# Optimization experiments

Measured on AMD Instinct MI355X. Metric: run time of the kernel, lower is better.

## Reference

```python
import math
import jax
import jax.numpy as jnp
from jax import lax
import numpy as np

D_MODEL = 1024
BATCH = 16
SEQ = 256
DEPTH = 2
DEC_BATCH = 4
DEC_SEQ = 1024
PAST_LEN = 256

GRID_W = 64
D_MIX = 1024
Q_BLK = 128
ROPE_BASE = 10000.0
NORM_EPS = 1e-6
NEG_INF = -1e30
F32 = jnp.float32
W_A = 256
H_A = 4
N_A = 64
LORA_W = 64
LORA_A = 64
GN_EPS = 64e-5
W_B = 256
H_B = 4
KV_B = 2
G_B = 2
HD_B = 64
WINDOW = 128
W_C = 256
NB_C = 4
BS_C = 64
CONV_W = 4
C_RG = 8.0
W_D = 256
H_D = 4
DQ_D = 32
HD_D = 64

PROJ_SIZES = (W_A, W_A, W_A, LORA_W, LORA_A, W_A,
              H_B * HD_B, KV_B * HD_B, KV_B * HD_B, W_B,
              W_C, W_C,
              H_D * 2 * DQ_D, H_D * 2 * DQ_D, H_D * HD_D, W_D)
P_TOTAL = 3456


def split_cols(p):
    idx = np.cumsum(PROJ_SIZES)[:-1].tolist()
    return jnp.split(p, idx, axis=-1)


def rms_norm(x, g, eps=NORM_EPS):
    xf = x.astype(F32)
    y = xf * lax.rsqrt(jnp.mean(jnp.square(xf), -1, keepdims=True) + eps)
    return (y * g.astype(F32)).astype(x.dtype)


def grid_positions(n_tok):
    rows = n_tok // GRID_W
    row = jnp.repeat(jnp.arange(rows), GRID_W).astype(F32)
    col = jnp.tile(jnp.arange(GRID_W), rows).astype(F32)
    return row, col


def rope_1d(x, pos):
    d = x.shape[-1]
    inv = ROPE_BASE ** (-jnp.arange(0, d, 2, dtype=F32) / d)
    ang = pos[:, None] * inv[None]
    shape = (1, x.shape[1]) + (1,) * (x.ndim - 3) + (d // 2,)
    cos = jnp.cos(ang).reshape(shape)
    sin = jnp.sin(ang).reshape(shape)
    xf = x.astype(F32)
    x1, x2 = xf[..., :d // 2], xf[..., d // 2:]
    return jnp.concatenate([x1 * cos - x2 * sin, x1 * sin + x2 * cos], -1).astype(x.dtype)


def rope_2d(x, row, col):
    h = x.shape[-1] // 2
    return jnp.concatenate([rope_1d(x[..., :h], row), rope_1d(x[..., h:], col)], -1)


def over_query_blocks(fn, q):
    b, t = q.shape[:2]
    nb = t // Q_BLK
    qb = jnp.moveaxis(q.reshape((b, nb, Q_BLK) + q.shape[2:]), 1, 0)
    out = lax.map(lambda a: fn(a[0], a[1]), (jnp.arange(nb), qb))
    return jnp.moveaxis(out, 0, 1).reshape((b, t) + out.shape[3:])


def wkv7_scan(r, w, k, v, kk, a, s0, reverse):
    def step(s, inp):
        r_t, w_t, k_t, v_t, kk_t, a_t = inp
        sa = jnp.einsum('bhij,bhj->bhi', s, -kk_t)
        s = (s * w_t[:, :, None, :] + sa[..., None] * (kk_t * a_t)[:, :, None, :]
             + v_t[..., None] * k_t[:, :, None, :])
        return s, jnp.einsum('bhij,bhj->bhi', s, r_t)
    xs = tuple(jnp.moveaxis(z.astype(F32), 1, 0) for z in (r, w, k, v, kk, a))
    s_fin, y = lax.scan(step, s0.astype(F32), xs, reverse=reverse)
    return s_fin, jnp.moveaxis(y, 0, 1)


def rwkv_branch(r, k, v, wd, ad, lp, s0):
    b, t = r.shape[:2]
    heads = lambda z: z.reshape(b, t, H_A, N_A)
    kk = heads(k * lp['rwkv_k_k']).astype(F32)
    kk = kk * lax.rsqrt(jnp.sum(kk * kk, -1, keepdims=True) + 1e-12)
    wd_t = jnp.tanh(wd)
    ys, finals = [], []
    for d, rev in enumerate((False, True)):
        w_log = -jax.nn.softplus(-(lp['rwkv_w0'][d] + wd_t @ lp['rwkv_w_up'][d]).astype(F32)) - 0.5
        decay = jnp.exp(-jnp.exp(w_log))
        a = jax.nn.sigmoid((lp['rwkv_a0'][d] + ad @ lp['rwkv_a_up'][d]).astype(F32))
        k_d = k.astype(F32) * (1.0 + (a - 1.0) * lp['rwkv_k_a'].astype(F32))
        s_fin, y = wkv7_scan(heads(r), heads(decay), heads(k_d), heads(v), kk, heads(a), s0[:, d], rev)
        ys.append(y)
        finals.append(s_fin)
    y = ys[0] + ys[1]
    mu = jnp.mean(y, -1, keepdims=True)
    var = jnp.mean(jnp.square(y - mu), -1, keepdims=True)
    y = ((y - mu) * lax.rsqrt(var + GN_EPS)).reshape(b, t, W_A) * lp['rwkv_gn_g'].astype(F32) + lp['rwkv_gn_b'].astype(F32)
    bonus = jnp.sum(heads(r).astype(F32) * heads(k).astype(F32) * lp['rwkv_r_k'].astype(F32), -1, keepdims=True) * heads(v).astype(F32)
    y = y + bonus.reshape(b, t, W_A)
    return y.astype(r.dtype), jnp.stack(finals, 1)


def sink_gqa_block(qj, key_sets, sink):
    scale = HD_B ** -0.5
    logits = []
    for k, v, m in key_sets:
        s = jnp.einsum('bqhgd,bkhd->bhgqk', qj, k).astype(F32) * scale
        if m is not None:
            s = jnp.where(m, s, NEG_INF)
        logits.append(s)
    b, q = qj.shape[:2]
    sink_l = jnp.broadcast_to(sink.astype(F32).reshape(1, KV_B, G_B, 1, 1), (b, KV_B, G_B, q, 1))
    p = jax.nn.softmax(jnp.concatenate(logits + [sink_l], -1), -1)
    out, off = None, 0
    for k, v, m in key_sets:
        n = k.shape[1]
        o = jnp.einsum('bhgqk,bkhd->bqhgd', p[..., off:off + n].astype(v.dtype), v)
        out = o if out is None else out + o
        off += n
    return out


def window_latent(q, k, v, ck, cv, sink):
    t = q.shape[1]
    pad = ((0, 0), (Q_BLK, Q_BLK), (0, 0), (0, 0))
    kp = jnp.pad(k, pad)
    vp = jnp.pad(v, pad)

    def blk(j, qj):
        kj = lax.dynamic_slice_in_dim(kp, j * Q_BLK, 3 * Q_BLK, axis=1)
        vj = lax.dynamic_slice_in_dim(vp, j * Q_BLK, 3 * Q_BLK, axis=1)
        qpos = j * Q_BLK + jnp.arange(Q_BLK)
        kpos = (j - 1) * Q_BLK + jnp.arange(3 * Q_BLK)
        valid = (jnp.abs(kpos[None] - qpos[:, None]) <= WINDOW) & (kpos[None] >= 0) & (kpos[None] < t)
        return sink_gqa_block(qj, [(kj, vj, valid), (ck, cv, None)], sink)
    return over_query_blocks(blk, q)


def conv_centred(x, w, bias):
    t = x.shape[1]
    xp = jnp.pad(x, ((0, 0), (CONV_W // 2, CONV_W - 1 - CONV_W // 2), (0, 0)))
    y = bias + xp[:, 0:t] * w[0]
    for i in range(1, CONV_W):
        y = y + xp[:, i:i + t] * w[i]
    return y


def lin_combine(e1, e2):
    a1, b1 = e1
    a2, b2 = e2
    return a1 * a2, a2 * b1 + b2


def rglru_branch(x, lp, h0):
    b, t = x.shape[:2]
    x = conv_centred(x, lp['lru_conv_w'], lp['lru_conv_b'])
    xb = x.reshape(b, t, NB_C, BS_C)
    ys, finals = [], []
    for d, rev in enumerate((False, True)):
        gate_a = jax.nn.sigmoid((jnp.einsum('btnd,nde->btne', xb, lp['lru_wa'][d]).reshape(b, t, W_C) + lp['lru_ba'][d]).astype(F32))
        gate_x = jax.nn.sigmoid((jnp.einsum('btnd,nde->btne', xb, lp['lru_wx'][d]).reshape(b, t, W_C) + lp['lru_bx'][d]).astype(F32))
        log_a = -C_RG * gate_a * jax.nn.softplus(-lp['lru_lambda'][d].astype(F32))
        a = jnp.exp(log_a)
        u = jnp.sqrt(-jnp.expm1(2.0 * log_a)) * (gate_x * x.astype(F32))
        a_cum, h = lax.associative_scan(lin_combine, (a, u), reverse=rev, axis=1)
        h = h + a_cum * h0[:, d][:, None].astype(F32)
        ys.append(h)
        finals.append(h[:, 0] if rev else h[:, -1])
    return (ys[0] + ys[1]).astype(x.dtype), jnp.stack(finals, 1)


def diff_block(qj, key_sets, lam):
    s = jnp.concatenate([jnp.einsum('bqhmd,bkhmd->bhmqk', qj, k) for k, _ in key_sets], -1).astype(F32) * (DQ_D ** -0.5)
    p = jax.nn.softmax(s, -1)
    p = p[:, :, 0] - lam * p[:, :, 1]
    out, off = None, 0
    for k, v in key_sets:
        n = k.shape[1]
        o = jnp.einsum('bhqk,bkhd->bqhd', p[..., off:off + n].astype(v.dtype), v)
        out = o if out is None else out + o
        off += n
    return out


def diff_attend(q, key_sets, lp, lam_init):
    b, t = q.shape[:2]
    lq1, lk1, lq2, lk2 = lp['diff_lambda'].astype(F32)
    lam = jnp.exp(jnp.sum(lq1 * lk1)) - jnp.exp(jnp.sum(lq2 * lk2)) + lam_init
    y = over_query_blocks(lambda j, qj: diff_block(qj, key_sets, lam), q)
    y = rms_norm(y, lp['diff_subln_g']) * (1.0 - lam_init)
    return y.reshape(b, t, W_D)


def mixer(h, lp, lam_init, cache):
    b, t = h.shape[:2]
    (ar, ak, av, awd, aad, ag, bq, bk, bv, bg, cx, cg, dq, dk, dv, dg) = split_cols(h @ lp['w_in'])
    latent = cache is not None
    s0_a = cache['rwkv'] if latent else jnp.zeros((b, 2, H_A, N_A, N_A), F32)
    ya, st_a = rwkv_branch(ar, ak, av, awd, aad, lp, s0_a)
    bq = bq.reshape(b, t, KV_B, G_B, HD_B)
    bk = bk.reshape(b, t, KV_B, HD_B)
    bv = bv.reshape(b, t, KV_B, HD_B)
    dq = dq.reshape(b, t, H_D, 2, DQ_D)
    dk = dk.reshape(b, t, H_D, 2, DQ_D)
    dv = dv.reshape(b, t, H_D, HD_D)
    if latent:
        row, col = grid_positions(t)
        yb = window_latent(rope_2d(bq, row, col), rope_2d(bk, row, col), bv,
                           cache['win_k'], cache['win_v'], lp['win_sink'])
        yd = diff_attend(rope_2d(dq, row, col),
                         [(rope_2d(dk, row, col), dv), (cache['diff_k'], cache['diff_v'])], lp, lam_init)
    else:
        yb = over_query_blocks(lambda j, qj: sink_gqa_block(qj, [(bk, bv, None)], lp['win_sink']), bq)
        yd = diff_attend(dq, [(dk, dv)], lp, lam_init)
    h0_c = cache['lru'] if latent else jnp.zeros((b, 2, W_C), F32)
    yc, st_c = rglru_branch(cx, lp, h0_c)
    y = jnp.concatenate([ya * jax.nn.silu(ag), yb.reshape(b, t, W_B) * jax.nn.silu(bg),
                         yc * jax.nn.silu(cg), yd * jax.nn.silu(dg)], -1) @ lp['w_out']
    new_cache = None if latent else (bk, bv, dk, dv, st_a, st_c)
    return y, new_cache


def layer(x, cvec, lp, lam_init, cache):
    mod = jax.nn.silu(cvec) @ lp['w_mod'] + lp['b_mod']
    shift, scale, gate = jnp.split(mod[:, None, :], 3, -1)
    h = rms_norm(x, lp['g_pre']) * (1.0 + scale) + shift
    y, new_cache = mixer(h, lp, lam_init, cache)
    return x + gate * rms_norm(y, lp['g_post']), new_cache


def setup_inputs(seed: int = 0) -> dict:
    key = jax.random.key(seed)
    ks = iter(jax.random.split(key, 48))
    nrm = lambda shape, s=1.0: jax.random.normal(next(ks), shape, F32) * s
    L = DEPTH
    u = jax.random.uniform(next(ks), (L, 2, W_C), F32, 0.9, 0.999)
    sl = u ** (1.0 / C_RG)
    lru_lambda = jnp.log(sl) - jnp.log1p(-sl)
    rwkv_w0 = jax.random.uniform(next(ks), (L, 2, W_A), F32, -6.0, 1.0)
    return {
        'x_prompt': nrm((BATCH, SEQ, D_MODEL)),
# ... rest of the reference not shown
```

## Files before the change

kernel.hip:

```cpp
#include <hip/hip_runtime.h>
#include <cstdio>
#include <cstdint>

typedef unsigned short bf16_t;
typedef short bf16x8 __attribute__((ext_vector_type(8)));
typedef float f32x4 __attribute__((ext_vector_type(4)));
typedef unsigned u32x4 __attribute__((ext_vector_type(4)));
typedef unsigned u32x2 __attribute__((ext_vector_type(2)));
#define DI __device__ __forceinline__

#define O_YP 0
#define O_NWK 8388608
#define O_NWV 9437184
#define O_NDK 10485760
#define O_NDV 12582912
#define O_NSR 14680064
#define O_NSL 15728640

#define NTOK 8192
#define PW 3456

struct Params {
  const float *x_prompt, *x_sample, *c, *cwk, *cwv, *cdk, *cdv, *st_rwkv, *st_lru, *c_ctx, *w_mod, *b_mod, *g_pre, *g_post, *w_in, *w_out;
  const float *rw_w0, *rw_wup, *rw_a0, *rw_aup, *rw_kk, *rw_ka, *rw_rk, *rw_gng, *rw_gnb, *win_sink;
  const float *lru_cw, *lru_cb, *lru_wa, *lru_ba, *lru_wx, *lru_bx, *lru_lam, *diff_lam, *diff_g;
  float* out;
  float* MOD; bf16_t* WINT; bf16_t* WOUTT; bf16_t* CWK; bf16_t* CWVT; bf16_t* CDK; bf16_t* CDVT;
  bf16_t* H; bf16_t* P; float* NKK; float* AW; float* AB; float* AKD; float* YA; float* LA; float* LU;
  bf16_t* QBR; bf16_t* KBR; bf16_t* QDR; bf16_t* KDR; bf16_t* VBT; bf16_t* VDT; float* OB; float* OD; float* Y2; float* LC; unsigned* bar; bf16_t* RWT; bf16_t* LWT;
  int rep[8];
  int rep2[8];
};

DI void lds_barrier() { asm volatile("s_waitcnt lgkmcnt(0)\n\ts_barrier" ::: "memory"); }
DI int tid_opaque() { int t = threadIdx.x; asm volatile("" : "+v"(t)); return t; }
DI bf16_t f2bf(float x) { unsigned u = __float_as_uint(x); u += 0x7fffu + ((u >> 16) & 1u); return (bf16_t)(u >> 16); }
DI float bf2f(bf16_t b) { return __uint_as_float(((unsigned)b) << 16); }
DI unsigned pack2(float a, float b) { return (unsigned)f2bf(a) | ((unsigned)f2bf(b) << 16); }
DI float bflo(unsigned u) { return __uint_as_float(u << 16); }
DI float bfhi(unsigned u) { return __uint_as_float(u & 0xffff0000u); }
DI void ld4bf(const bf16_t* q, float (&o)[4]) { u32x2 u = *(const u32x2*)q; o[0] = bflo(u.x); o[1] = bfhi(u.x); o[2] = bflo(u.y); o[3] = bfhi(u.y); }
DI void st4bf(bf16_t* q, const float (&v)[4]) { u32x2 u; u.x = pack2(v[0], v[1]); u.y = pack2(v[2], v[3]); *(u32x2*)q = u; }
DI float wave_sum(float v) { for (int o = 32; o > 0; o >>= 1) v += __shfl_xor(v, o); return v; }
DI float sigmoidf_(float x) { return 1.0f / (1.0f + expf(-x)); }
DI float fsigmoid(float x) { return __builtin_amdgcn_rcpf(1.0f + __expf(-x)); }
DI float wave_sum_dpp(float v) {
  v += __builtin_bit_cast(float, __builtin_amdgcn_update_dpp(0, __builtin_bit_cast(int, v), 0xB1, 0xf, 0xf, true));
  v += __builtin_bit_cast(float, __builtin_amdgcn_update_dpp(0, __builtin_bit_cast(int, v), 0x4E, 0xf, 0xf, true));
  v += __builtin_bit_cast(float, __builtin_amdgcn_update_dpp(0, __builtin_bit_cast(int, v), 0x141, 0xf, 0xf, true));
  v += __builtin_bit_cast(float, __builtin_amdgcn_update_dpp(0, __builtin_bit_cast(int, v), 0x140, 0xf, 0xf, true));
  const int iv = __builtin_bit_cast(int, v);
  return __builtin_bit_cast(float, __builtin_amdgcn_readlane(iv, 0)) + __builtin_bit_cast(float, __builtin_amdgcn_readlane(iv, 16)) + __builtin_bit_cast(float, __builtin_amdgcn_readlane(iv, 32)) + __builtin_bit_cast(float, __builtin_amdgcn_readlane(iv, 48));
}
DI float siluf_(float x) { return x * __builtin_amdgcn_rcpf(1.0f + __expf(-x)); }
DI float softplusf_(float z) { return z > 20.f ? z : log1pf(expf(z)); }
DI f32x4 mfma16(bf16x8 a, bf16x8 b, f32x4 c) { return __builtin_amdgcn_mfma_f32_16x16x32_bf16(a, b, c, 0, 0, 0); }
DI float quad_sum(float v) {
  v += __builtin_bit_cast(float, __builtin_amdgcn_update_dpp(0, __builtin_bit_cast(int, v), 0xB1, 0xf, 0xf, true));
  v += __builtin_bit_cast(float, __builtin_amdgcn_update_dpp(0, __builtin_bit_cast(int, v), 0x4E, 0xf, 0xf, true));
  return v;
}


#define XB_TMO      128
#define XB_XCNT(j)  (256  + 64 * (j))
#define XB_XSUB(j)  (1280 + 64 * (j))
#define XB_XGEN(j)  (2304 + 64 * (j))
#define XB_TOP      3328
#define XB_TOPGEN   3392
#define XCD_BAR_WORDS 3456
#define XB_SPIN_CAP (1u << 18)
#define LAS __attribute__((address_space(3)))
DI unsigned xb_ld(unsigned* p)              { return __hip_atomic_load(p, __ATOMIC_RELAXED, __HIP_MEMORY_SCOPE_AGENT); }
DI unsigned xb_add(unsigned* p, unsigned v) { return __hip_atomic_fetch_add(p, v, __ATOMIC_RELAXED, __HIP_MEMORY_SCOPE_AGENT); }
DI unsigned xb_xcc_id() { return (unsigned)__builtin_amdgcn_s_getreg((3 << 11) | 20) & 0xFu; }
#define XB_SPIN(cond, bar) do { unsigned _sp = 0; while (cond) { __builtin_amdgcn_s_sleep(1); \
    if ((++_sp & 255u) == 0u) { if (xb_ld(&(bar)[XB_TMO])) break; if (_sp > XB_SPIN_CAP) { atomicAdd(&(bar)[XB_TMO], 1u); break; } } } } while (0)
struct XcdBarrier { unsigned* bar; unsigned x; volatile LAS unsigned* st; };
DI XcdBarrier xcd_barrier_post(unsigned* bar, volatile LAS unsigned* st) {
    XcdBarrier b; b.bar = bar; b.x = xb_xcc_id(); b.st = st;
    if (threadIdx.x == 0) (void)xb_add(&bar[XB_XCNT(b.x)], 1u);
    return b;
}
DI void xcd_barrier_complete(unsigned* bar, unsigned x, unsigned& nloc, unsigned& nx) {
    const unsigned G = gridDim.x * gridDim.y * gridDim.z;
    unsigned sum, cnt, mine, sp = 0u;
    for (;;) {
        sum = 0u; cnt = 0u; mine = 0u;
#pragma unroll
        for (unsigned j = 0; j < 16; ++j) { const unsigned c = xb_ld(&bar[XB_XCNT(j)]); sum += c; cnt += (c > 0u) ? 1u : 0u; mine = (j == x) ? c : mine; }
        if (sum == G) break;
// ... 71 lines not shown
      int n = tid & 31, kg = tid >> 5;
      float a0 = 0, a1 = 0, a2 = 0, a3 = 0, a4 = 0;
      const float* wp = p.w_mod + (size_t)l * 1024 * 3072 + nb + n;
      for (int k = kg * 128; k < kg * 128 + 128; ++k) {
        float w = wp[(size_t)k * 3072];
        a0 += sc[k] * w; a1 += sc[1024 + k] * w; a2 += sc[2048 + k] * w; a3 += sc[3072 + k] * w; a4 += sc[4096 + k] * w;
      }
      red[(kg * 5 + 0) * 32 + n] = a0; red[(kg * 5 + 1) * 32 + n] = a1; red[(kg * 5 + 2) * 32 + n] = a2; red[(kg * 5 + 3) * 32 + n] = a3; red[(kg * 5 + 4) * 32 + n] = a4;
      __syncthreads();
      if (tid < 160) { int v = tid >> 5, nn = tid & 31; float s = p.b_mod[l * 3072 + nb + nn]; for (int q = 0; q < 8; ++q) s += red[(q * 5 + v) * 32 + nn]; p.MOD[(size_t)(l * 5 + v) * 3072 + nb + nn] = s; }
      __syncthreads();
    } else if (it < n3) {
      int i2 = it - n2; int bl = i2 >> 3, r = i2 & 7, pt = r >> 1, ct = r & 1;
      transpose_tile<float>(p.cwv + (size_t)bl * 256 * 128 + (size_t)pt * 64 * 128 + ct * 64, 128,
                            p.CWVT + (size_t)bl * 128 * 256 + (size_t)ct * 64 * 256 + pt * 64, 256, lds);
    } else if (it < n4) {
      int i2 = it - n3; int bl = i2 >> 4, r = i2 & 15, pt = r >> 2, ct = r & 3;
      transpose_tile<float>(p.cdv + (size_t)bl * 256 * 256 + (size_t)pt * 64 * 256 + ct * 64, 256,
                            p.CDVT + (size_t)bl * 256 * 256 + (size_t)ct * 64 * 256 + pt * 64, 256, lds);
    } else if (it >= n6) {
      int i2 = it - n6; int l = i2 >> 4, mat = (i2 >> 2) & 3, n = i2 & 3;
      const float* src = (mat < 2 ? p.lru_wa : p.lru_wx) + (size_t)(((l * 2 + (mat & 1)) * 4 + n)) * 4096;
      transpose_tile<float>(src, 64, p.LWT + (size_t)(((l * 4 + mat) * 4 + n)) * 4096, 64, lds);
    } else if (it >= n5) {
      int i2 = it - n5; int l = i2 >> 4, mat = (i2 >> 2) & 3, ct = i2 & 3;
      const float* src = (mat < 2 ? p.rw_wup : p.rw_aup) + (size_t)(l * 2 + (mat & 1)) * 64 * 256 + ct * 64;
      transpose_tile<float>(src, 256, p.RWT + ((size_t)(l * 4 + mat) * 256 + ct * 64) * 64, 64, lds);
    } else {
      int i2 = it - n4;
      const float* src; bf16_t* dst;
      if (i2 < 64) { src = p.cwk + (size_t)i2 * 4096; dst = p.CWK + (size_t)i2 * 4096; }
      else { src = p.cdk + (size_t)(i2 - 64) * 4096; dst = p.CDK + (size_t)(i2 - 64) * 4096; }
      for (int i = tid * 4; i < 4096; i += 1024) { float4 v = *(const float4*)(src + i); uint2 o; o.x = pack2(v.x, v.y); o.y = pack2(v.z, v.w); *(uint2*)(dst + i) = o; }
    }
  }
}

__device__ void phase_norm(const Params& p, int stage) {
  const int tid0 = tid_opaque();
  const int lane = tid0 & 63, wave = tid0 >> 6;
#pragma unroll 1
  for (int tok = blockIdx.x * 4 + wave; tok < NTOK; tok += gridDim.x * 4) {
    const int mv = tok < 4096 ? 0 : 1 + ((tok - 4096) >> 10);
    const float* xin;
    if (stage <= 1) xin = tok < 4096 ? p.x_prompt + (size_t)tok * 1024 : p.x_sample + (size_t)(tok - 4096) * 1024;
    else xin = p.out + (size_t)tok * 1024;
    float4 x[4];
#pragma unroll
    for (int i = 0; i < 4; ++i) x[i] = *(const float4*)(xin + i * 256 + lane * 4);
    if (stage >= 1) {
      const int lp = stage - 1;
      float4 y[4]; float ss = 0.f;
#pragma unroll
      for (int i = 0; i < 4; ++i) { y[i] = *(const float4*)(p.Y2 + (size_t)tok * 1024 + i * 256 + lane * 4); ss += y[i].x * y[i].x + y[i].y * y[i].y + y[i].z * y[i].z + y[i].w * y[i].w; }
      ss = wave_sum(ss);
      const float rstd = rsqrtf(ss * (1.0f / 1024.0f) + 1e-6f);
      const float* gate = p.MOD + (size_t)(lp * 5 + mv) * 3072 + 2048;
      const float* gp = p.g_post + lp * 1024;
#pragma unroll
      for (int i = 0; i < 4; ++i) {
        const int col = i * 256 + lane * 4;
        float4 g = *(const float4*)(gate + col), q = *(const float4*)(gp + col);
        x[i].x += g.x * (y[i].x * rstd * q.x); x[i].y += g.y * (y[i].y * rstd * q.y); x[i].z += g.z * (y[i].z * rstd * q.z); x[i].w += g.w * (y[i].w * rstd * q.w);
        *(float4*)(p.out + (size_t)tok * 1024 + col) = x[i];
      }
    }
    if (stage <= 1) {
      const int l = stage;
      float ss = 0.f;
#pragma unroll
      for (int i = 0; i < 4; ++i) ss += x[i].x * x[i].x + x[i].y * x[i].y + x[i].z * x[i].z + x[i].w * x[i].w;
      ss = wave_sum(ss);
      const float rstd = rsqrtf(ss * (1.0f / 1024.0f) + 1e-6f);
      const float* md = p.MOD + (size_t)(l * 5 + mv) * 3072;
      const float* gp = p.g_pre + l * 1024;
#pragma unroll
      for (int i = 0; i < 4; ++i) {
        const int col = i * 256 + lane * 4;
        float4 sh = *(const float4*)(md + col), sc = *(const float4*)(md + 1024 + col), g = *(const float4*)(gp + col);
        float h0 = x[i].x * rstd * g.x * (1.f + sc.x) + sh.x, h1 = x[i].y * rstd * g.y * (1.f + sc.y) + sh.y;
        float h2 = x[i].z * rstd * g.z * (1.f + sc.z) + sh.z, h3 = x[i].w * rstd * g.w * (1.f + sc.w) + sh.w;
        uint2 o; o.x = pack2(h0, h1); o.y = pack2(h2, h3);
        *(uint2*)(p.H + (size_t)tok * 1024 + col) = o;
      }
    }
  }
}

template <int MODE>
__device__ void phase_gemm(const Params& p, int l, unsigned char* smem) {
  const bf16_t* A = p.H;
  const bf16_t* Bt = MODE == 0 ? p.WINT + (size_t)l * PW * 1024 : p.WOUTT + (size_t)l * 1024 * 1024;
  const int N = MODE == 0 ? PW : 1024, K = 1024;
  const int NTN = N / 128;
  bf16_t* As = (bf16_t*)smem; bf16_t* Bs = As + 128 * 64;
  const int xcd = blockIdx.x & 7, slot = blockIdx.x >> 3, nslot = (gridDim.x + 7 - xcd) >> 3;
  const int nx = (NTN - xcd + 7) >> 3;
#pragma unroll 1
  for (int j = slot; j < 64 * nx; j += nslot) {
    const int tid = tid_opaque(), lane = tid & 63, wave = tid >> 6, wm = wave >> 1, wn = wave & 1, r16 = lane & 15, quad = lane >> 4;
    const int tm = j / nx, tn = xcd + 8 * (j % nx), m0 = tm * 128, n0 = tn * 128;
    f32x4 acc[4][4];
#pragma unroll
    for (int i = 0; i < 4; ++i)
#pragma unroll
      for (int j = 0; j < 4; ++j) acc[i][j] = (f32x4){0.f, 0.f, 0.f, 0.f};
    u32x4 ra0[4], rb0[4];
    const int lrow = tid >> 3, lc8 = tid & 7;
    const bf16_t* ga = A + (size_t)(m0 + lrow) * K + lc8 * 8;
    const bf16_t* gb = Bt + (size_t)(n0 + lrow) * K + lc8 * 8;
    const int swz_w = (lc8 ^ ((lrow >> 1) & 7)) * 8, swz_r = (r16 >> 1) & 7;
    bf16_t* const sa_ = As + lrow * 64 + swz_w; bf16_t* const sb_ = Bs + lrow * 64 + swz_w;
#define G_LOAD(RA, RB, KT) { _Pragma("unroll") for (int i = 0; i < 4; ++i) { RA[i] = *(const u32x4*)(ga + (size_t)i * 32 * K + (KT) * 64); RB[i] = *(const u32x4*)(gb + (size_t)i * 32 * K + (KT) * 64); } }
#define G_STORE(RA, RB) { _Pragma("unroll") for (int i = 0; i < 4; ++i) { *(u32x4*)(sa_ + i * 32 * 64) = RA[i]; *(u32x4*)(sb_ + i * 32 * 64) = RB[i]; } }
#define G_COMPUTE() { _Pragma("unroll") for (int ks = 0; ks < 2; ++ks) { bf16x8 af[4], bfr[4]; \
      _Pragma("unroll") for (int i = 0; i < 4; ++i) { af[i] = *(const bf16x8*)(As + (wm * 64 + i * 16 + r16) * 64 + (((ks * 4 + quad) ^ swz_r) * 8)); bfr[i] = *(const bf16x8*)(Bs + (wn * 64 + i * 16 + r16) * 64 + (((ks * 4 + quad) ^ swz_r) * 8)); } \
      _Pragma("unroll") for (int mi = 0; mi < 4; ++mi) _Pragma("unroll") for (int ni = 0; ni < 4; ++ni) acc[mi][ni] = mfma16(bfr[ni], af[mi], acc[mi][ni]); } }
    G_LOAD(ra0, rb0, 0);
    G_STORE(ra0, rb0);
    __syncthreads();
#pragma unroll 1
    for (int kt = 0; kt < 16; ++kt) {
      if (kt + 1 < 16) G_LOAD(ra0, rb0, kt + 1);
      __builtin_amdgcn_sched_barrier(0);
      G_COMPUTE();
      lds_barrier();
      if (kt + 1 < 16) { G_STORE(ra0, rb0); lds_barrier(); }
    }
#undef G_LOAD
#undef G_STORE
#undef G_COMPUTE
#pragma unroll
    for (int mi = 0; mi < 4; ++mi)
#pragma unroll
      for (int ni = 0; ni < 4; ++ni) {
        const int m = m0 + wm * 64 + mi * 16 + r16, n = n0 + wn * 64 + ni * 16 + quad * 4;
        const f32x4 v = acc[mi][ni];
        if (MODE == 0) {
          uint2 o; o.x = pack2(v[0], v[1]); o.y = pack2(v[2], v[3]);
          *(uint2*)(p.P + (size_t)m * PW + n) = o;
          if (m0 < 4096) {
            const int row = ((m >> 8) * 2 + l) * 256 + (m & 255);
            float* dst = nullptr;
            if (tn == 11) dst = p.out + O_NWK + (size_t)row * 128 + (n - 1408);
            else if (tn == 12) dst = p.out + O_NWV + (size_t)row * 128 + (n - 1536);
            else if (tn == 21 || tn == 22) dst = p.out + O_NDK + (size_t)row * 256 + (n - 2688);
            else if (tn == 23 || tn == 24) dst = p.out + O_NDV + (size_t)row * 256 + (n - 2944);
            if (dst) *(float4*)dst = (float4){v[0], v[1], v[2], v[3]};
          }
        } else {
          *(float4*)(p.Y2 + (size_t)m * 1024 + n) = (float4){v[0], v[1], v[2], v[3]};
        }
      }
  }
}

DI void unpack8(u32x4 u, float (&o)[8]) { o[0] = bflo(u.x); o[1] = bfhi(u.x); o[2] = bflo(u.y); o[3] = bfhi(u.y); o[4] = bflo(u.z); o[5] = bfhi(u.z); o[6] = bflo(u.w); o[7] = bfhi(u.w); }
DI bf16x8 pack8(const float (&o)[8]) { u32x4 u; u.x = pack2(o[0], o[1]); u.y = pack2(o[2], o[3]); u.z = pack2(o[4], o[5]); u.w = pack2(o[6], o[7]); return __builtin_bit_cast(bf16x8, u); }

__device__ void pre_rwkv(const Params& p, int l, int item) {
  const int tid = tid_opaque(), lane = tid & 63, h = tid >> 6, r16 = lane & 15, quad = lane >> 4;
  const int tok = item * 16 + r16;
  const bf16_t* pr = p.P + (size_t)tok * PW;
  bf16x8 wdf[2], adf[2];
#pragma unroll
  for (int ks = 0; ks < 2; ++ks) {
    float o[8]; unpack8(*(const u32x4*)(pr + 768 + ks * 32 + quad * 8), o);
#pragma unroll
    for (int j = 0; j < 8; ++j) o[j] = 1.0f - 2.0f * __builtin_amdgcn_rcpf(1.0f + __expf(2.0f * o[j]));
    wdf[ks] = pack8(o);
    adf[ks] = *(const bf16x8*)(pr + 832 + ks * 32 + quad * 8);
  }
  float kv[4][4];
#pragma unroll
  for (int ct = 0; ct < 4; ++ct) ld4bf(pr + 256 + h * 64 + ct * 16 + quad * 4, kv[ct]);
  const bf16_t* wt = p.RWT + (size_t)l * 4 * 256 * 64;
  float ss = 0.f;
#pragma unroll
  for (int ct = 0; ct < 4; ++ct) {
    const f32x4 kkc = *(const f32x4*)(p.rw_kk + l * 256 + h * 64 + ct * 16 + quad * 4);
#pragma unroll
    for (int r = 0; r < 4; ++r) { const float q = kv[ct][r] * kkc[r]; ss += q * q; }
  }
  ss += __shfl_xor(ss, 16); ss += __shfl_xor(ss, 32);
  const float rn = rsqrtf(ss + 1e-12f);
#pragma unroll
  for (int ct = 0; ct < 4; ++ct) {
    f32x4 acc[4];
    const int c0 = h * 64 + ct * 16 + quad * 4;
    bf16x8 wfr[4][2];
#pragma unroll
    for (int mat = 0; mat < 4; ++mat)
#pragma unroll
      for (int ks = 0; ks < 2; ++ks) wfr[mat][ks] = *(const bf16x8*)(wt + ((size_t)mat * 256 + h * 64 + ct * 16 + r16) * 64 + ks * 32 + quad * 8);
    const f32x4 kkc = *(const f32x4*)(p.rw_kk + l * 256 + c0), kac = *(const f32x4*)(p.rw_ka + l * 256 + c0);
    const f32x4 w00 = *(const f32x4*)(p.rw_w0 + (l * 2 + 0) * 256 + c0), w01 = *(const f32x4*)(p.rw_w0 + (l * 2 + 1) * 256 + c0);
    const f32x4 a00 = *(const f32x4*)(p.rw_a0 + (l * 2 + 0) * 256 + c0), a01 = *(const f32x4*)(p.rw_a0 + (l * 2 + 1) * 256 + c0);
    __builtin_amdgcn_sched_barrier(0);
#pragma unroll
    for (int mat = 0; mat < 4; ++mat) {
      f32x4 a = {0.f, 0.f, 0.f, 0.f};
#pragma unroll
      for (int ks = 0; ks < 2; ++ks) a = mfma16(wfr[mat][ks], mat < 2 ? wdf[ks] : adf[ks], a);
      acc[mat] = a;
// ... 237 lines not shown
      for (int q = 0; q < NY; ++q) yk[q] = (s == q * LR + g) ? y0 : yk[q];
      if (s + 2 < 16) rw_load<E>(cb + (s + 2) * 384, g, i, oa);
      const float y1 = rw_step<E>(S, ob2);
#pragma unroll
      for (int q = 0; q < NY; ++q) yk[q] = (s + 1 == q * LR + g) ? y1 : yk[q];
    }
#pragma unroll
    for (int q = 0; q < NY; ++q) { const int step = ck * 16 + q * LR + g; const int t = d ? T - 1 - step : step; yout[(size_t)t * 256] = yk[q]; }
  };
  __builtin_amdgcn_s_setprio(2);
  RW_GLOAD(rfA, rbA, 0); RW_SSTORE(rfA, rbA, 0); RW_GLOAD(rfA, rbA, 1); RW_GLOAD(rfB, rbB, 2);
  __syncthreads();
#pragma unroll 1
  for (int ck = 0; ck < nch; ck += 2) {
    compute(ck);
    RW_SSTORE(rfA, rbA, 1);
    if (ck + 3 < nch) RW_GLOAD(rfA, rbA, ck + 3);
    lds_barrier();
    compute(ck + 1);
    if (ck + 2 < nch) RW_SSTORE(rfB, rbB, 0);
    if (ck + 4 < nch) RW_GLOAD(rfB, rbB, ck + 4);
    lds_barrier();
  }
  __builtin_amdgcn_s_setprio(0);
#undef RW_GLOAD
#undef RW_SSTORE
  if (seq < 16) {
    float* so = p.out + O_NSR + ((((size_t)seq * 2 + l) * 2 + d) * 4 + h) * 4096 + i * 64;
#pragma unroll
    for (int m = 0; m < NM; ++m) *(f32x4*)(so + 4 * (g + LR * m)) = (f32x4){S[2 * m].x, S[2 * m].y, S[2 * m + 1].x, S[2 * m + 1].y};
  }
}

__device__ void lru_scan(const Params& p, int l, int item) {
  const int c = tid_opaque();
  int seq, d;
  if (item < 8) { seq = 16 + (item >> 1); d = item & 1; } else { seq = (item - 8) >> 1; d = item & 1; }
  const int T = seq < 16 ? 256 : 1024, tokb = seq < 16 ? seq * 256 : 4096 + (seq - 16) * 1024;
  const int NC = T >> 4;
  float h = seq >= 16 ? p.st_lru[(((seq - 16) * 2 + l) * 2 + d) * 256 + c] : 0.f;
  const float* la = p.LA + (size_t)d * NTOK * 256 + c; const float* lu = p.LU + (size_t)d * NTOK * 256 + c;
  float* lc = p.LC + (size_t)d * 512 * 256 + (size_t)(tokb >> 4) * 256 + c;
  for (int k0 = 0; k0 < NC; k0 += 8) {
    float a[8], u[8];
#pragma unroll
    for (int q = 0; q < 8; ++q) { const int k = d ? NC - 1 - (k0 + q) : k0 + q; const size_t idx = (size_t)(tokb + k * 16 + (d ? 0 : 15)) * 256; a[q] = la[idx]; u[q] = lu[idx]; }
#pragma unroll
    for (int q = 0; q < 8; ++q) { const int k = d ? NC - 1 - (k0 + q) : k0 + q; lc[(size_t)k * 256] = h; h = a[q] * h + u[q]; }
  }
  if (seq < 16) p.out[O_NSL + ((seq * 2 + l) * 2 + d) * 256 + c] = h;
}

template <bool DIFF>
DI void attn_keytile(const bf16_t* Kp, int kstride, const bf16_t* Vtp, int vstride, const bf16x8 (&qf)[2], float scale_log2,
                     bool masked, int kpos0, int qpos, float (&m)[2], float (&lsum)[2], f32x4 (&o)[2][4], int lane) {
  const int r16 = lane & 15, quad = lane >> 4;
  constexpr int NS = DIFF ? 2 : 1;
  const f32x4 z4 = {0.f, 0.f, 0.f, 0.f};
  bf16x8 kf0[4], kf1[4], vfr[4][2];
  const bf16_t* krow = Kp + (size_t)(8 * (r16 >> 2) + (r16 & 3)) * kstride + quad * 8;
#pragma unroll
  for (int kt = 0; kt < 4; ++kt) {
    const bf16_t* kr = krow + (size_t)(32 * (kt >> 1) + 4 * (kt & 1)) * kstride;
    kf0[kt] = *(const bf16x8*)kr; if (!DIFF) kf1[kt] = *(const bf16x8*)(kr + 32);
  }
  if (!DIFF) {
#pragma unroll
    for (int dt = 0; dt < 4; ++dt)
#pragma unroll
      for (int s = 0; s < 2; ++s) vfr[dt][s] = *(const bf16x8*)(Vtp + (size_t)(dt * 16 + r16) * vstride + 32 * s + 8 * quad);
  }
  bf16x8 pf[NS][2];
#pragma unroll
  for (int st = 0; st < NS; ++st) {
    f32x4 sc[4];
#pragma unroll
    for (int kt = 0; kt < 4; ++kt) {
      if (!DIFF) { sc[kt] = mfma16(kf0[kt], qf[0], z4); sc[kt] = mfma16(kf1[kt], qf[1], sc[kt]); }
      else sc[kt] = mfma16(kf0[kt], qf[st], z4);
    }
    if (DIFF && st == 0) {
#pragma unroll
      for (int kt = 0; kt < 4; ++kt) kf0[kt] = *(const bf16x8*)(krow + (size_t)(32 * (kt >> 1) + 4 * (kt & 1)) * kstride + 32);
    }
    float mx = -3.0e38f;
#pragma unroll
    for (int kt = 0; kt < 4; ++kt)
#pragma unroll
      for (int r = 0; r < 4; ++r) {
        float x = sc[kt][r] * scale_log2;
        if (masked) { const int kp = kpos0 + 32 * (kt >> 1) + 8 * quad + 4 * (kt & 1) + r; const int dd = kp - qpos; if (dd > 128 || dd < -128) x = -1.0e30f; }
        sc[kt][r] = x; mx = fmaxf(mx, x);
      }
    mx = fmaxf(mx, __shfl_xor(mx, 16)); mx = fmaxf(mx, __shfl_xor(mx, 32));
    const float mnew = fmaxf(m[st], mx);
    const float alpha = exp2f(m[st] - mnew);
    m[st] = mnew;
    float ps = 0.f;
#pragma unroll
    for (int kt = 0; kt < 4; ++kt)
#pragma unroll
      for (int r = 0; r < 4; ++r) { const float e = exp2f(sc[kt][r] - mnew); sc[kt][r] = e; ps += e; }
    lsum[st] = lsum[st] * alpha + ps;
#pragma unroll
    for (int dt = 0; dt < 4; ++dt) o[st][dt] *= alpha;
#pragma unroll
    for (int s = 0; s < 2; ++s) {
      bf16x8 t;
#pragma unroll
      for (int j = 0; j < 8; ++j) t[j] = (short)f2bf(sc[2 * s + (j >> 2)][j & 3]);
      pf[st][s] = t;
    }
  }
#pragma unroll
  for (int dt = 0; dt < 4; ++dt)
#pragma unroll
    for (int s = 0; s < 2; ++s) {
      const bf16x8 vf = DIFF ? *(const bf16x8*)(Vtp + (size_t)(dt * 16 + r16) * vstride + 32 * s + 8 * quad) : vfr[dt][s];
#pragma unroll
      for (int st = 0; st < NS; ++st) o[st][dt] = mfma16(vf, pf[st][s], o[st][dt]);
    }
}

template <bool DIFF>
__device__ void attn_item(const Params& p, int l, bool sample, int sq  , int h, int qt) {
  const int tid = tid_opaque();
  const int lane = tid & 63, wave = tid >> 6, r16 = lane & 15, quad = lane >> 4;
  const int T = sample ? 1024 : 256;
  const int tokb = sample ? 4096 + sq * 1024 : sq * 256;
  const int q0 = qt * 64 + wave * 16;
  const int qpos = q0 + r16;
  const int kvh = DIFF ? h : (h >> 1);
  bf16x8 qf[2];
  {
    const bf16_t* qp;
    if (sample) qp = (DIFF ? p.QDR : p.QBR) + (size_t)(sq * 1024 + qpos) * 256 + h * 64;
    else qp = p.P + (size_t)(tokb + qpos) * PW + (DIFF ? 2432 : 1152) + h * 64;
    qf[0] = *(const bf16x8*)(qp + quad * 8); qf[1] = *(const bf16x8*)(qp + 32 + quad * 8);
  }
  float m[2] = {-3.0e38f, -3.0e38f}, lsum[2] = {0.f, 0.f};
  f32x4 o[2][4];
#pragma unroll
  for (int a = 0; a < 2; ++a)
#pragma unroll
    for (int b = 0; b < 4; ++b) o[a][b] = (f32x4){0.f, 0.f, 0.f, 0.f};
  const float scale_log2 = (DIFF ? 0.17677669529663687f : 0.125f) * 1.4426950408889634f;
  if (sample) {
    const int bl = sq * 2 + l;
    const bf16_t* K; const bf16_t* Vt; int ks;
    if (DIFF) { K = p.CDK + (size_t)bl * 256 * 256 + h * 64; ks = 256; Vt = p.CDVT + (size_t)bl * 256 * 256 + (size_t)(h * 64) * 256; }
    else { K = p.CWK + (size_t)bl * 256 * 128 + kvh * 64; ks = 128; Vt = p.CWVT + (size_t)bl * 128 * 256 + (size_t)(kvh * 64) * 256; }
    for (int kb = 0; kb < 256; kb += 64)
      attn_keytile<DIFF>(K + (size_t)kb * ks, ks, Vt + kb, 256, qf, scale_log2, false, 0, 0, m, lsum, o, lane);
  }
  {
    const bf16_t* K; const bf16_t* Vt; int ks;
    if (sample) {
      if (DIFF) { K = p.KDR + (size_t)(sq * 1024) * 256 + h * 64; ks = 256; Vt = p.VDT + (size_t)tokb * 256 + (size_t)(h * 64) * T; }
      else { K = p.KBR + (size_t)(sq * 1024) * 128 + kvh * 64; ks = 128; Vt = p.VBT + (size_t)tokb * 128 + (size_t)(kvh * 64) * T; }
    } else {
      if (DIFF) { K = p.P + (size_t)tokb * PW + 2688 + h * 64; ks = PW; Vt = p.VDT + (size_t)tokb * 256 + (size_t)(h * 64) * T; }
      else { K = p.P + (size_t)tokb * PW + 1408 + kvh * 64; ks = PW; Vt = p.VBT + (size_t)tokb * 128 + (size_t)(kvh * 64) * T; }
    }
    int kb0 = 0, kb1 = T; bool masked = false;
    if (sample && !DIFF) { const int qb = qt * 64; kb0 = qb - 128 < 0 ? 0 : qb - 128; kb1 = qb + 192 > T ? T : qb + 192; masked = true; }
    for (int kb = kb0; kb < kb1; kb += 64)
      attn_keytile<DIFF>(K + (size_t)kb * ks, ks, Vt + kb, T, qf, scale_log2, masked, kb, qpos, m, lsum, o, lane);
  }
  float l0 = lsum[0]; l0 += __shfl_xor(l0, 16); l0 += __shfl_xor(l0, 32);
  const int tok = tokb + qpos;
  if (!DIFF) {
    l0 += exp2f(p.win_sink[l * 4 + h] * 1.4426950408889634f - m[0]);
    const float inv = 1.0f / l0;
#pragma unroll
    for (int dt = 0; dt < 4; ++dt) {
      f32x4 v = o[0][dt] * inv;
      *(float4*)(p.OB + (size_t)tok * 256 + h * 64 + dt * 16 + quad * 4) = (float4){v[0], v[1], v[2], v[3]};
    }
  } else {
    float l1 = lsum[1]; l1 += __shfl_xor(l1, 16); l1 += __shfl_xor(l1, 32);
    float d1 = 0.f, d2 = 0.f;
    const float* dl = p.diff_lam + l * 128;
    for (int j = 0; j < 32; ++j) { d1 += dl[j] * dl[32 + j]; d2 += dl[64 + j] * dl[96 + j]; }
    const float lam_init = 0.8f - 0.6f * expf(-0.3f * (float)l);
    const float lam = expf(d1) - expf(d2) + lam_init;
    const float i0 = 1.0f / l0, i1 = lam / l1;
    f32x4 v[4]; float ss = 0.f;
#pragma unroll
    for (int dt = 0; dt < 4; ++dt) { v[dt] = o[0][dt] * i0 - o[1][dt] * i1; ss += v[dt][0] * v[dt][0] + v[dt][1] * v[dt][1] + v[dt][2] * v[dt][2] + v[dt][3] * v[dt][3]; }
    ss += __shfl_xor(ss, 16); ss += __shfl_xor(ss, 32);
    const float rstd = rsqrtf(ss * (1.0f / 64.0f) + 1e-6f) * (1.0f - lam_init);
#pragma unroll
    for (int dt = 0; dt < 4; ++dt) {
      const float4 g = *(const float4*)(p.diff_g + l * 64 + dt * 16 + quad * 4);
      *(float4*)(p.OD + (size_t)tok * 256 + h * 64 + dt * 16 + quad * 4) = (float4){v[dt][0] * rstd * g.x, v[dt][1] * rstd * g.y, v[dt][2] * rstd * g.z, v[dt][3] * rstd * g.w};
    }
  }
}

__device__ void mix_other(const Params& p, int l, int it) {
  if (it < 256) { attn_item<true>(p, l, true, it >> 6, (it >> 4) & 3, it & 15); return; }
  it -= 256;
  if (it < 40) { lru_scan(p, l, it); return; }
  it -= 40;
  if (it < 256) { attn_item<false>(p, l, true, it >> 6, (it >> 4) & 3, it & 15); return; }
  it -= 256;
  if (it < 256) { attn_item<true>(p, l, false, it >> 4, (it >> 2) & 3, it & 3); return; }
  it -= 256;
  attn_item<false>(p, l, false, it >> 4, (it >> 2) & 3, it & 3);
}

#define ES 4
#define EP 8
__device__ void mix_item(const Params& p, int l, int it, unsigned char* smem) {
  constexpr int NPS = 16 / ES, NPP = 16 / EP, NS = 32 * NPS, NP = 128 * NPP;
  if (it < NS) {
#pragma unroll 1
    for (int r = 0; r < p.rep2[0]; ++r) rwkv_chain<ES>(p, l, it / NPS, it % NPS, smem);
    return;
  }
  it -= NS;
  if (it < NP) {
#pragma unroll 1
    for (int r = 0; r < p.rep2[1]; ++r) rwkv_chain<EP>(p, l, 32 + it / NPP, it % NPP, smem);
    return;
  }
  it -= NP;
#pragma unroll 1
  for (int r = 0; r < p.rep2[2]; ++r) mix_other(p, l, it);
}
__device__ void phase_mix(const Params& p, int l, unsigned char* smem) {
  constexpr int NS = 32 * (16 / ES), NP = 128 * (16 / EP), NALL = NS + NP + 1064;
  const int G = gridDim.x, b = blockIdx.x;
  if (G >= 2 * NS) {
    if (b < NS) mix_item(p, l, b, smem);
    else {
#pragma unroll 1
      for (int it = NS + (b - NS); it < NALL; it += G - NS) mix_item(p, l, it, smem);
    }
  } else {
#pragma unroll 1
    for (int it = b; it < NALL; it += G) mix_item(p, l, it, smem);
  }
}

DI float sum16(float v) { v += __shfl_xor(v, 1); v += __shfl_xor(v, 2); v += __shfl_xor(v, 4); v += __shfl_xor(v, 8); return v; }

__device__ void phase_post(const Params& p, int l) {
// ... 141 lines not shown
```

Baseline: 937.6 us.

## Merge attention key-tile loops with K prefetch, bf16 Y2 buffer, hardware bf16 packing

The context and local key-tile loops are merged into a single loop over tiles. The next tile's K fragments are prefetched while the current tile's softmax runs, which hides load latency. The output-projection scratch Y2 is now stored as bf16 instead of fp32, which halves its write and read traffic. Manual bf16 rounding is replaced with the builtin vector convert, and exp2f is replaced with the hardware exp2 intrinsic. In exchange, the residual branch output loses precision, and the prefetch raises register pressure.

```diff
diff --git a/kernel.hip b/kernel.hip
--- a/kernel.hip
+++ b/kernel.hip
@@ -36,7 +36,9 @@
 DI int tid_opaque() { int t = threadIdx.x; asm volatile("" : "+v"(t)); return t; }
 DI bf16_t f2bf(float x) { unsigned u = __float_as_uint(x); u += 0x7fffu + ((u >> 16) & 1u); return (bf16_t)(u >> 16); }
 DI float bf2f(bf16_t b) { return __uint_as_float(((unsigned)b) << 16); }
-DI unsigned pack2(float a, float b) { return (unsigned)f2bf(a) | ((unsigned)f2bf(b) << 16); }
+typedef float f32x2_ __attribute__((ext_vector_type(2)));
+typedef __bf16 bf16x2_t __attribute__((ext_vector_type(2)));
+DI unsigned pack2(float a, float b) { f32x2_ v = {a, b}; bf16x2_t r = __builtin_convertvector(v, bf16x2_t); return __builtin_bit_cast(unsigned, r); }
 DI float bflo(unsigned u) { return __uint_as_float(u << 16); }
 DI float bfhi(unsigned u) { return __uint_as_float(u & 0xffff0000u); }
 DI void ld4bf(const bf16_t* q, float (&o)[4]) { u32x2 u = *(const u32x2*)q; o[0] = bflo(u.x); o[1] = bfhi(u.x); o[2] = bflo(u.y); o[3] = bfhi(u.y); }
@@ -214,7 +216,7 @@
       const int lp = stage - 1;
       float4 y[4]; float ss = 0.f;
 #pragma unroll
-      for (int i = 0; i < 4; ++i) { y[i] = *(const float4*)(p.Y2 + (size_t)tok * 1024 + i * 256 + lane * 4); ss += y[i].x * y[i].x + y[i].y * y[i].y + y[i].z * y[i].z + y[i].w * y[i].w; }
+      for (int i = 0; i < 4; ++i) { float yv[4]; ld4bf((const bf16_t*)p.Y2 + (size_t)tok * 1024 + i * 256 + lane * 4, yv); y[i] = make_float4(yv[0], yv[1], yv[2], yv[3]); ss += y[i].x * y[i].x + y[i].y * y[i].y + y[i].z * y[i].z + y[i].w * y[i].w; }
       ss = wave_sum(ss);
       const float rstd = rsqrtf(ss * (1.0f / 1024.0f) + 1e-6f);
       const float* gate = p.MOD + (size_t)(lp * 5 + mv) * 3072 + 2048;
@@ -311,7 +313,7 @@
             if (dst) *(float4*)dst = (float4){v[0], v[1], v[2], v[3]};
           }
         } else {
-          *(float4*)(p.Y2 + (size_t)m * 1024 + n) = (float4){v[0], v[1], v[2], v[3]};
+          { u32x2 o; o.x = pack2(v[0], v[1]); o.y = pack2(v[2], v[3]); *(u32x2*)((bf16_t*)p.Y2 + (size_t)m * 1024 + n) = o; }
         }
       }
   }
@@ -655,78 +657,8 @@
 }
 
 template <bool DIFF>
-DI void attn_keytile(const bf16_t* Kp, int kstride, const bf16_t* Vtp, int vstride, const bf16x8 (&qf)[2], float scale_log2,
-                     bool masked, int kpos0, int qpos, float (&m)[2], float (&lsum)[2], f32x4 (&o)[2][4], int lane) {
-  const int r16 = lane & 15, quad = lane >> 4;
+__device__ void attn_item(const Params& p, int l, bool sample, int sq  , int h, int qt) {
   constexpr int NS = DIFF ? 2 : 1;
-  const f32x4 z4 = {0.f, 0.f, 0.f, 0.f};
-  bf16x8 kf0[4], kf1[4], vfr[4][2];
-  const bf16_t* krow = Kp + (size_t)(8 * (r16 >> 2) + (r16 & 3)) * kstride + quad * 8;
-#pragma unroll
-  for (int kt = 0; kt < 4; ++kt) {
-    const bf16_t* kr = krow + (size_t)(32 * (kt >> 1) + 4 * (kt & 1)) * kstride;
-    kf0[kt] = *(const bf16x8*)kr; if (!DIFF) kf1[kt] = *(const bf16x8*)(kr + 32);
-  }
-  if (!DIFF) {
-#pragma unroll
-    for (int dt = 0; dt < 4; ++dt)
-#pragma unroll
-      for (int s = 0; s < 2; ++s) vfr[dt][s] = *(const bf16x8*)(Vtp + (size_t)(dt * 16 + r16) * vstride + 32 * s + 8 * quad);
-  }
-  bf16x8 pf[NS][2];
-#pragma unroll
-  for (int st = 0; st < NS; ++st) {
-    f32x4 sc[4];
-#pragma unroll
-    for (int kt = 0; kt < 4; ++kt) {
-      if (!DIFF) { sc[kt] = mfma16(kf0[kt], qf[0], z4); sc[kt] = mfma16(kf1[kt], qf[1], sc[kt]); }
-      else sc[kt] = mfma16(kf0[kt], qf[st], z4);
-    }
-    if (DIFF && st == 0) {
-#pragma unroll
-      for (int kt = 0; kt < 4; ++kt) kf0[kt] = *(const bf16x8*)(krow + (size_t)(32 * (kt >> 1) + 4 * (kt & 1)) * kstride + 32);
-    }
-    float mx = -3.0e38f;
-#pragma unroll
-    for (int kt = 0; kt < 4; ++kt)
-#pragma unroll
-      for (int r = 0; r < 4; ++r) {
-        float x = sc[kt][r] * scale_log2;
-        if (masked) { const int kp = kpos0 + 32 * (kt >> 1) + 8 * quad + 4 * (kt & 1) + r; const int dd = kp - qpos; if (dd > 128 || dd < -128) x = -1.0e30f; }
-        sc[kt][r] = x; mx = fmaxf(mx, x);
-      }
-    mx = fmaxf(mx, __shfl_xor(mx, 16)); mx = fmaxf(mx, __shfl_xor(mx, 32));
-    const float mnew = fmaxf(m[st], mx);
-    const float alpha = exp2f(m[st] - mnew);
-    m[st] = mnew;
-    float ps = 0.f;
-#pragma unroll
-    for (int kt = 0; kt < 4; ++kt)
-#pragma unroll
-      for (int r = 0; r < 4; ++r) { const float e = exp2f(sc[kt][r] - mnew); sc[kt][r] = e; ps += e; }
-    lsum[st] = lsum[st] * alpha + ps;
-#pragma unroll
-    for (int dt = 0; dt < 4; ++dt) o[st][dt] *= alpha;
-#pragma unroll
-    for (int s = 0; s < 2; ++s) {
-      bf16x8 t;
-#pragma unroll
-      for (int j = 0; j < 8; ++j) t[j] = (short)f2bf(sc[2 * s + (j >> 2)][j & 3]);
-      pf[st][s] = t;
-    }
-  }
-#pragma unroll
-  for (int dt = 0; dt < 4; ++dt)
-#pragma unroll
-    for (int s = 0; s < 2; ++s) {
-      const bf16x8 vf = DIFF ? *(const bf16x8*)(Vtp + (size_t)(dt * 16 + r16) * vstride + 32 * s + 8 * quad) : vfr[dt][s];
-#pragma unroll
-      for (int st = 0; st < NS; ++st) o[st][dt] = mfma16(vf, pf[st][s], o[st][dt]);
-    }
-}
-
-template <bool DIFF>
-__device__ void attn_item(const Params& p, int l, bool sample, int sq  , int h, int qt) {
   const int tid = tid_opaque();
   const int lane = tid & 63, wave = tid >> 6, r16 = lane & 15, quad = lane >> 4;
   const int T = sample ? 1024 : 256;
@@ -748,37 +680,111 @@
 #pragma unroll
     for (int b = 0; b < 4; ++b) o[a][b] = (f32x4){0.f, 0.f, 0.f, 0.f};
   const float scale_log2 = (DIFF ? 0.17677669529663687f : 0.125f) * 1.4426950408889634f;
+  const int nctx = sample ? 4 : 0;
+  const bf16_t* Kc = nullptr; const bf16_t* Vc = nullptr; int ksc = 0;
   if (sample) {
     const int bl = sq * 2 + l;
-    const bf16_t* K; const bf16_t* Vt; int ks;
-    if (DIFF) { K = p.CDK + (size_t)bl * 256 * 256 + h * 64; ks = 256; Vt = p.CDVT + (size_t)bl * 256 * 256 + (size_t)(h * 64) * 256; }
-    else { K = p.CWK + (size_t)bl * 256 * 128 + kvh * 64; ks = 128; Vt = p.CWVT + (size_t)bl * 128 * 256 + (size_t)(kvh * 64) * 256; }
-    for (int kb = 0; kb < 256; kb += 64)
-      attn_keytile<DIFF>(K + (size_t)kb * ks, ks, Vt + kb, 256, qf, scale_log2, false, 0, 0, m, lsum, o, lane);
-  }
+    if (DIFF) { Kc = p.CDK + (size_t)bl * 256 * 256 + h * 64; ksc = 256; Vc = p.CDVT + (size_t)bl * 256 * 256 + (size_t)(h * 64) * 256; }
+    else { Kc = p.CWK + (size_t)bl * 256 * 128 + kvh * 64; ksc = 128; Vc = p.CWVT + (size_t)bl * 128 * 256 + (size_t)(kvh * 64) * 256; }
+  }
+  const bf16_t* Kl; const bf16_t* Vl; int ksl;
+  if (sample) {
+    if (DIFF) { Kl = p.KDR + (size_t)(sq * 1024) * 256 + h * 64; ksl = 256; Vl = p.VDT + (size_t)tokb * 256 + (size_t)(h * 64) * T; }
+    else { Kl = p.KBR + (size_t)(sq * 1024) * 128 + kvh * 64; ksl = 128; Vl = p.VBT + (size_t)tokb * 128 + (size_t)(kvh * 64) * T; }
+  } else {
+    if (DIFF) { Kl = p.P + (size_t)tokb * PW + 2688 + h * 64; ksl = PW; Vl = p.VDT + (size_t)tokb * 256 + (size_t)(h * 64) * T; }
+    else { Kl = p.P + (size_t)tokb * PW + 1408 + kvh * 64; ksl = PW; Vl = p.VBT + (size_t)tokb * 128 + (size_t)(kvh * 64) * T; }
+  }
+  int kb0 = 0, kb1 = T; bool lmask = false;
+  if (sample && !DIFF) { const int qb = qt * 64; kb0 = qb - 128 < 0 ? 0 : qb - 128; kb1 = qb + 192 > T ? T : qb + 192; lmask = true; }
+  const int nt = nctx + ((kb1 - kb0) >> 6);
+  const int rowoff = 8 * (r16 >> 2) + (r16 & 3);
+  auto ktile = [&](int t, int& kst) -> const bf16_t* {
+    if (t < nctx) { kst = ksc; return Kc + (size_t)(t * 64 + rowoff) * ksc + quad * 8; }
+    kst = ksl; return Kl + (size_t)(kb0 + (t - nctx) * 64 + rowoff) * ksl + quad * 8;
+  };
+  const f32x4 z4 = {0.f, 0.f, 0.f, 0.f};
+  bf16x8 kf0[4], kf1[4];
   {
-    const bf16_t* K; const bf16_t* Vt; int ks;
-    if (sample) {
-      if (DIFF) { K = p.KDR + (size_t)(sq * 1024) * 256 + h * 64; ks = 256; Vt = p.VDT + (size_t)tokb * 256 + (size_t)(h * 64) * T; }
-      else { K = p.KBR + (size_t)(sq * 1024) * 128 + kvh * 64; ks = 128; Vt = p.VBT + (size_t)tokb * 128 + (size_t)(kvh * 64) * T; }
-    } else {
-      if (DIFF) { K = p.P + (size_t)tokb * PW + 2688 + h * 64; ks = PW; Vt = p.VDT + (size_t)tokb * 256 + (size_t)(h * 64) * T; }
-      else { K = p.P + (size_t)tokb * PW + 1408 + kvh * 64; ks = PW; Vt = p.VBT + (size_t)tokb * 128 + (size_t)(kvh * 64) * T; }
-    }
-    int kb0 = 0, kb1 = T; bool masked = false;
-    if (sample && !DIFF) { const int qb = qt * 64; kb0 = qb - 128 < 0 ? 0 : qb - 128; kb1 = qb + 192 > T ? T : qb + 192; masked = true; }
-    for (int kb = kb0; kb < kb1; kb += 64)
-      attn_keytile<DIFF>(K + (size_t)kb * ks, ks, Vt + kb, T, qf, scale_log2, masked, kb, qpos, m, lsum, o, lane);
+    int kst; const bf16_t* kr = ktile(0, kst);
+#pragma unroll
+    for (int kt = 0; kt < 4; ++kt) { const bf16_t* q = kr + (size_t)(32 * (kt >> 1) + 4 * (kt & 1)) * kst; kf0[kt] = *(const bf16x8*)q; if (!DIFF) kf1[kt] = *(const bf16x8*)(q + 32); }
+  }
+#pragma unroll 1
+  for (int t = 0; t < nt; ++t) {
+    const bool isctx = t < nctx;
+    int kst; const bf16_t* kr = ktile(t, kst);
+    const bf16_t* Vtp = isctx ? Vc + t * 64 : Vl + kb0 + (t - nctx) * 64;
+    const int vstride = isctx ? 256 : T;
+    const bool masked = !isctx && lmask;
+    const int kpos0 = kb0 + (t - nctx) * 64;
+    bf16x8 vfr[4][2];
+#pragma unroll
+    for (int dt = 0; dt < 4; ++dt)
+#pragma unroll
+      for (int s2 = 0; s2 < 2; ++s2) vfr[dt][s2] = *(const bf16x8*)(Vtp + (size_t)(dt * 16 + r16) * vstride + 32 * s2 + 8 * quad);
+    bf16x8 pf[NS][2];
+#pragma unroll
+    for (int st = 0; st < NS; ++st) {
+      f32x4 sc[4];
+#pragma unroll
+      for (int kt = 0; kt < 4; ++kt) {
+        if (!DIFF) { sc[kt] = mfma16(kf0[kt], qf[0], z4); sc[kt] = mfma16(kf1[kt], qf[1], sc[kt]); }
+        else sc[kt] = mfma16(kf0[kt], qf[st], z4);
+      }
+      if (DIFF && st == 0) {
+#pragma unroll
+        for (int kt = 0; kt < 4; ++kt) kf0[kt] = *(const bf16x8*)(kr + (size_t)(32 * (kt >> 1) + 4 * (kt & 1)) * kst + 32);
+      } else if (t + 1 < nt) {
+        int kst2; const bf16_t* kr2 = ktile(t + 1, kst2);
+#pragma unroll
+        for (int kt = 0; kt < 4; ++kt) { const bf16_t* q = kr2 + (size_t)(32 * (kt >> 1) + 4 * (kt & 1)) * kst2; kf0[kt] = *(const bf16x8*)q; if (!DIFF) kf1[kt] = *(const bf16x8*)(q + 32); }
+      }
+      float mx = -3.0e38f;
+#pragma unroll
+      for (int kt = 0; kt < 4; ++kt)
+#pragma unroll
+        for (int r = 0; r < 4; ++r) {
+          float x = sc[kt][r] * scale_log2;
+          if (masked) { const int kp = kpos0 + 32 * (kt >> 1) + 8 * quad + 4 * (kt & 1) + r; const int dd = kp - qpos; if (dd > 128 || dd < -128) x = -1.0e30f; }
+          sc[kt][r] = x; mx = fmaxf(mx, x);
+        }
+      mx = fmaxf(mx, __shfl_xor(mx, 16)); mx = fmaxf(mx, __shfl_xor(mx, 32));
+      const float mnew = fmaxf(m[st], mx);
+      const float alpha = __builtin_amdgcn_exp2f(m[st] - mnew);
+      m[st] = mnew;
+      float ps = 0.f;
+#pragma unroll
+      for (int kt = 0; kt < 4; ++kt)
+#pragma unroll
+        for (int r = 0; r < 4; ++r) { const float e = __builtin_amdgcn_exp2f(sc[kt][r] - mnew); sc[kt][r] = e; ps += e; }
+      lsum[st] = lsum[st] * alpha + ps;
+#pragma unroll
+      for (int dt = 0; dt < 4; ++dt) o[st][dt] *= alpha;
+#pragma unroll
+      for (int s2 = 0; s2 < 2; ++s2) {
+        u32x4 tt;
+        tt.x = pack2(sc[2 * s2][0], sc[2 * s2][1]); tt.y = pack2(sc[2 * s2][2], sc[2 * s2][3]);
+        tt.z = pack2(sc[2 * s2 + 1][0], sc[2 * s2 + 1][1]); tt.w = pack2(sc[2 * s2 + 1][2], sc[2 * s2 + 1][3]);
+        pf[st][s2] = __builtin_bit_cast(bf16x8, tt);
+      }
+    }
+#pragma unroll
+    for (int dt = 0; dt < 4; ++dt)
+#pragma unroll
+      for (int s2 = 0; s2 < 2; ++s2)
+#pragma unroll
+        for (int st = 0; st < NS; ++st) o[st][dt] = mfma16(vfr[dt][s2], pf[st][s2], o[st][dt]);
   }
   float l0 = lsum[0]; l0 += __shfl_xor(l0, 16); l0 += __shfl_xor(l0, 32);
   const int tok = tokb + qpos;
   if (!DIFF) {
-    l0 += exp2f(p.win_sink[l * 4 + h] * 1.4426950408889634f - m[0]);
+    l0 += __builtin_amdgcn_exp2f(p.win_sink[l * 4 + h] * 1.4426950408889634f - m[0]);
     const float inv = 1.0f / l0;
 #pragma unroll
     for (int dt = 0; dt < 4; ++dt) {
       f32x4 v = o[0][dt] * inv;
-      *(float4*)(p.OB + (size_t)tok * 256 + h * 64 + dt * 16 + quad * 4) = (float4){v[0], v[1], v[2], v[3]};
+      *(f32x4*)(p.OB + (size_t)tok * 256 + h * 64 + dt * 16 + quad * 4) = v;
     }
   } else {
     float l1 = lsum[1]; l1 += __shfl_xor(l1, 16); l1 += __shfl_xor(l1, 32);
@@ -795,8 +801,8 @@
     const float rstd = rsqrtf(ss * (1.0f / 64.0f) + 1e-6f) * (1.0f - lam_init);
 #pragma unroll
     for (int dt = 0; dt < 4; ++dt) {
-      const float4 g = *(const float4*)(p.diff_g + l * 64 + dt * 16 + quad * 4);
-      *(float4*)(p.OD + (size_t)tok * 256 + h * 64 + dt * 16 + quad * 4) = (float4){v[dt][0] * rstd * g.x, v[dt][1] * rstd * g.y, v[dt][2] * rstd * g.z, v[dt][3] * rstd * g.w};
+      const f32x4 g = *(const f32x4*)(p.diff_g + l * 64 + dt * 16 + quad * 4);
+      *(f32x4*)(p.OD + (size_t)tok * 256 + h * 64 + dt * 16 + quad * 4) = v[dt] * rstd * g;
     }
   }
 }
```

Result: faster. 911.3 us (-2.8%).
